# Kernel optimization log

Hardware: AMD Instinct MI355X
Metric: run time of the kernel (lower is better)

The kernel has to match this reference:

```python
"""Hybrid decoder trunk: DEPTH layers, each a single pre-RMSNorm mixer sub-layer with three
parallel causal token mixers fed by ONE combined input projection:
  A) differential attention (two softmax maps per head, difference weighted by learned lambda),
  B) native sparse attention (compressed / gathered top-k selected blocks / sliding window, gated),
  C) multi-scale causal pooling mixer (trailing means over 2/4/8/16 positions minus the token).
Each mixer output is multiplied by a SiLU gate path (Mamba-block style widening), projected to
D_MODEL, the three branches are merged with per-channel sigmoid gates computed from the normalised
input, then one output projection is added to the residual stream.
Input  x: (BATCH, SEQ, D_MODEL) float32.  Output: (BATCH, SEQ, D_MODEL).
"""
import math
import jax, jax.numpy as jnp
from jax import lax
import numpy as np

D_MODEL = 1024
BATCH = 2
SEQ = 8192
DEPTH = 2

BRANCH_WIDTH = D_MODEL // 2
A_DK = 64
A_DV = 2 * A_DK
A_HEADS = BRANCH_WIDTH // A_DV
A_QK = A_HEADS * 2 * A_DK
B_DK = 64
B_DV = 64
B_HEADS = BRANCH_WIDTH // B_DV
B_GROUPS = 2
B_HPG = B_HEADS // B_GROUPS
CMP_LEN = 32
CMP_STRIDE = 16
SLC_LEN = 64
SLC_TOPK = 16
WIN = 512
PHI_HIDDEN = 256
N_NSA_BRANCH = 3
C_WIDTH = BRANCH_WIDTH
C_WINDOWS = (2, 4, 8, 16)
C_GROUPS = len(C_WINDOWS)
C_GDIM = C_WIDTH // C_GROUPS
N_BRANCH = 3

Q_BLOCK = 128
EPS = 1e-6
NEG_INF = -1e30
BIG = 1e30

SPLIT_SIZES = (A_QK, A_QK, BRANCH_WIDTH, BRANCH_WIDTH,
               B_HEADS * B_DK, N_NSA_BRANCH * 2 * B_GROUPS * B_DK,
               B_HEADS * N_NSA_BRANCH, BRANCH_WIDTH,
               C_WIDTH, C_WIDTH,
               N_BRANCH * D_MODEL)
N_IN = sum(SPLIT_SIZES)


def rms_norm(x, g):
    xf = x.astype(jnp.float32)
    y = xf * lax.rsqrt(jnp.mean(xf * xf, axis=-1, keepdims=True) + EPS)
    return (y * g.astype(jnp.float32)).astype(x.dtype)


def diff_attention(q, k, v, lam):
    Bn, H, _, S, dk = q.shape
    dv = v.shape[-1]
    scale = dk ** -0.5
    key_pos = jnp.arange(S)

    def block(i):
        q0 = i * Q_BLOCK
        qb = lax.dynamic_slice_in_dim(q, q0, Q_BLOCK, axis=3)
        sc = jnp.einsum('bhmqd,bhmkd->bhmqk', qb, k).astype(jnp.float32) * scale
        qpos = q0 + jnp.arange(Q_BLOCK)
        mask = key_pos[None, :] <= qpos[:, None]
        p = jax.nn.softmax(jnp.where(mask, sc, NEG_INF), axis=-1)
        w = p[:, :, 0] - lam * p[:, :, 1]
        return jnp.einsum('bhqk,bhkd->bhqd', w.astype(v.dtype), v)

    out = lax.map(block, jnp.arange(S // Q_BLOCK))
    return out.transpose(1, 2, 0, 3, 4).reshape(Bn, H, S, dv)


def compress_blocks(kv, pos, w1, w2):
    S, d = kv.shape[2], kv.shape[3]
    nc = (S - CMP_LEN) // CMP_STRIDE + 1
    idx = np.arange(nc)[:, None] * CMP_STRIDE + np.arange(CMP_LEN)[None, :]
    blocks = kv[:, :, idx] + pos
    flat = blocks.reshape(blocks.shape[0], blocks.shape[1], nc, CMP_LEN * d)
    return jax.nn.silu(flat @ w1) @ w2


def overlap_matrix(S):
    nc = (S - CMP_LEN) // CMP_STRIDE + 1
    ns = S // SLC_LEN
    cs = np.arange(nc) * CMP_STRIDE
    ce = cs + CMP_LEN
    ss = np.arange(ns) * SLC_LEN
    se = ss + SLC_LEN
    ov = np.clip(np.minimum(ce[:, None], se[None, :]) - np.maximum(cs[:, None], ss[None, :]), 0, None)
    return jnp.asarray(ov / CMP_LEN, dtype=jnp.float32)


def nsa_attention(q, k_cmp, v_cmp, k_slc, v_slc, k_win_pad, v_win_pad, gates):
    Bn, G, Hg, S, dk = q.shape
    nc = k_cmp.shape[2]
    ns = k_slc.shape[2]
    topk = min(SLC_TOPK, ns)
    scale = dk ** -0.5
    ov = overlap_matrix(S)
    cmp_end = jnp.arange(nc) * CMP_STRIDE + CMP_LEN - 1
    blk = jnp.arange(ns)
    bi = jnp.arange(Bn)[:, None, None, None]
    gi = jnp.arange(G)[None, :, None, None]

    def block(i):
        q0 = i * Q_BLOCK
        qb = lax.dynamic_slice_in_dim(q, q0, Q_BLOCK, axis=3)
        gb = lax.dynamic_slice_in_dim(gates, q0, Q_BLOCK, axis=3)
        qpos = q0 + jnp.arange(Q_BLOCK)
        sc = jnp.einsum('bghqd,bgnd->bghqn', qb, k_cmp).astype(jnp.float32) * scale
        cmask = cmp_end[None, :] <= qpos[:, None]
        has_cmp = jnp.any(cmask, axis=-1)[:, None].astype(jnp.float32)
        p_cmp = jax.nn.softmax(jnp.where(cmask, sc, NEG_INF), axis=-1) * has_cmp
        o_cmp = jnp.einsum('bghqn,bgnd->bghqd', p_cmp.astype(v_cmp.dtype), v_cmp)
        imp = jnp.einsum('bghqn,ns->bgqs', p_cmp, ov)
        cur = (qpos // SLC_LEN)[:, None]
        forced = (blk[None, :] == 0) | (blk[None, :] == cur) | (blk[None, :] == cur - 1)
        imp = jnp.where(forced, BIG, imp)
        imp = jnp.where(blk[None, :] > cur, NEG_INF, imp)
        _, idx = lax.top_k(imp, topk)
        kb = k_slc[bi, gi, idx]
        vb = v_slc[bi, gi, idx]
        tok = idx[..., None] * SLC_LEN + jnp.arange(SLC_LEN)
        smask = (tok <= qpos[:, None, None])[:, :, None]
        ss = jnp.einsum('bghqd,bgqnld->bghqnl', qb, kb).astype(jnp.float32) * scale
        ss = jnp.where(smask, ss, NEG_INF)
        ps = jax.nn.softmax(ss.reshape(ss.shape[:4] + (-1,)), axis=-1).reshape(ss.shape)
        o_slc = jnp.einsum('bghqnl,bgqnld->bghqd', ps.astype(vb.dtype), vb)
        kw = lax.dynamic_slice_in_dim(k_win_pad, q0, Q_BLOCK + WIN, axis=2)
        vw = lax.dynamic_slice_in_dim(v_win_pad, q0, Q_BLOCK + WIN, axis=2)
        kpos = q0 - WIN + jnp.arange(Q_BLOCK + WIN)
        wmask = ((kpos[None, :] <= qpos[:, None]) & (kpos[None, :] > qpos[:, None] - WIN)
                 & (kpos[None, :] >= 0))
        sw = jnp.einsum('bghqd,bgkd->bghqk', qb, kw).astype(jnp.float32) * scale
        pw = jax.nn.softmax(jnp.where(wmask, sw, NEG_INF), axis=-1)
        o_win = jnp.einsum('bghqk,bgkd->bghqd', pw.astype(vw.dtype), vw)
        return gb[..., 0:1] * o_cmp + gb[..., 1:2] * o_slc + gb[..., 2:3] * o_win

    out = lax.map(block, jnp.arange(S // Q_BLOCK))
    return out.transpose(1, 2, 3, 0, 4, 5).reshape(Bn, G, Hg, S, -1)


def pool_mixer(u, w_grp, scale):
    Bn, S, C = u.shape
    ug = u.reshape(Bn, S, C_GROUPS, C_GDIM).astype(jnp.float32)
    cs = jnp.pad(jnp.cumsum(ug, axis=1), ((0, 0), (1, 0), (0, 0), (0, 0)))
    t = jnp.arange(S)
    means = []
    for g, w in enumerate(C_WINDOWS):
        start = jnp.maximum(t + 1 - w, 0)
        cnt = (t + 1 - start).astype(jnp.float32)
        means.append((cs[:, 1:, g] - cs[:, start, g]) / cnt[None, :, None])
    pooled = (jnp.stack(means, axis=2) - ug).astype(u.dtype)
    y = jnp.einsum('bsgc,gcd->bsgd', pooled, w_grp)
    return y.reshape(Bn, S, C) * scale


def setup_inputs(seed: int = 0) -> dict:
    key = jax.random.key(seed)
    ks = jax.random.split(key, 20)
    L, D = DEPTH, D_MODEL
    nrm = lambda k, shape, s: jax.random.normal(k, shape, jnp.float32) * s
    return {
        'x': nrm(ks[0], (BATCH, SEQ, D), 1.0),
        'norm_g': 1.0 + nrm(ks[1], (L, D), 0.1),
        'w_in': nrm(ks[2], (L, D, N_IN), D ** -0.5),
        'a_q_g': 1.0 + nrm(ks[3], (L, A_DK), 0.1),
        'a_k_g': 1.0 + nrm(ks[4], (L, A_DK), 0.1),
        'a_lam': nrm(ks[5], (L, 4, A_DK), 0.1),
        'a_subln_g': 1.0 + nrm(ks[6], (L, A_DV), 0.1),
        'b_q_g': 1.0 + nrm(ks[7], (L, B_DK), 0.1),
        'b_k_g': 1.0 + nrm(ks[8], (L, N_NSA_BRANCH, B_DK), 0.1),
        'b_cmp_pos': nrm(ks[9], (L, 2, CMP_LEN, B_DK), 0.1),
        'b_phi_w1': nrm(ks[10], (L, 2, CMP_LEN * B_DK, PHI_HIDDEN), (CMP_LEN * B_DK) ** -0.5),
        'b_phi_w2': nrm(ks[11], (L, 2, PHI_HIDDEN, B_DK), PHI_HIDDEN ** -0.5),
        'c_w': nrm(ks[12], (L, C_GROUPS, C_GDIM, C_GDIM), C_GDIM ** -0.5),
        'c_scale': 1.0 + nrm(ks[13], (L, C_WIDTH), 0.1),
        'w_branch': nrm(ks[14], (L, N_BRANCH, BRANCH_WIDTH, D), BRANCH_WIDTH ** -0.5),
        'w_out': nrm(ks[15], (L, D, D), D ** -0.5),
    }


def reference(x, norm_g, w_in, a_q_g, a_k_g, a_lam, a_subln_g, b_q_g, b_k_g, b_cmp_pos,
              b_phi_w1, b_phi_w2, c_w, c_scale, w_branch, w_out):
    Bn, S, D = x.shape
    split_at = [int(v) for v in np.cumsum(SPLIT_SIZES)[:-1]]
    for l in range(DEPTH):
        h = rms_norm(x, norm_g[l])
        z = h @ w_in[l]
        aq, ak, av, ag, bq, bkv, bbg, bg, cu, cg, mg = jnp.split(z, split_at, axis=-1)

        qa = rms_norm(aq.reshape(Bn, S, A_HEADS, 2, A_DK), a_q_g[l]).transpose(0, 2, 3, 1, 4)
        ka = rms_norm(ak.reshape(Bn, S, A_HEADS, 2, A_DK), a_k_g[l]).transpose(0, 2, 3, 1, 4)
        va = av.reshape(Bn, S, A_HEADS, A_DV).transpose(0, 2, 1, 3)
        lam_init = 0.8 - 0.6 * math.exp(-0.3 * l)
        lp = a_lam[l].astype(jnp.float32)
        lam = jnp.exp(jnp.sum(lp[0] * lp[1])) - jnp.exp(jnp.sum(lp[2] * lp[3])) + lam_init
        oa = diff_attention(qa, ka, va, lam).transpose(0, 2, 1, 3)
        oa = (rms_norm(oa, a_subln_g[l]) * (1.0 - lam_init)).reshape(Bn, S, BRANCH_WIDTH)
        ya = (oa * jax.nn.silu(ag)) @ w_branch[l, 0]

        qb = rms_norm(bq.reshape(Bn, S, B_GROUPS, B_HPG, B_DK), b_q_g[l]).transpose(0, 2, 3, 1, 4)
        kv = bkv.reshape(Bn, S, N_NSA_BRANCH, 2, B_GROUPS, B_DK).transpose(2, 3, 0, 4, 1, 5)
        gates = jax.nn.sigmoid(bbg.reshape(Bn, S, B_GROUPS, B_HPG, N_NSA_BRANCH)).transpose(0, 2, 3, 1, 4)
        k_cmp = rms_norm(compress_blocks(kv[0, 0], b_cmp_pos[l, 0], b_phi_w1[l, 0], b_phi_w2[l, 0]), b_k_g[l, 0])
        v_cmp = compress_blocks(kv[0, 1], b_cmp_pos[l, 1], b_phi_w1[l, 1], b_phi_w2[l, 1])
        ns = S // SLC_LEN
        k_slc = rms_norm(kv[1, 0], b_k_g[l, 1]).reshape(Bn, B_GROUPS, ns, SLC_LEN, B_DK)
        v_slc = kv[1, 1].reshape(Bn, B_GROUPS, ns, SLC_LEN, B_DV)
        pad = ((0, 0), (0, 0), (WIN, 0), (0, 0))
        k_win = jnp.pad(rms_norm(kv[2, 0], b_k_g[l, 2]), pad)
        v_win = jnp.pad(kv[2, 1], pad)
        ob = nsa_attention(qb, k_cmp, v_cmp, k_slc, v_slc, k_win, v_win, gates)
        ob = ob.transpose(0, 3, 1, 2, 4).reshape(Bn, S, BRANCH_WIDTH)
        yb = (ob * jax.nn.silu(bg)) @ w_branch[l, 1]

        oc = pool_mixer(cu, c_w[l], c_scale[l])
        yc = (oc * jax.nn.silu(cg)) @ w_branch[l, 2]

        g = jax.nn.sigmoid(mg.reshape(Bn, S, N_BRANCH, D))
        merged = g[:, :, 0] * ya + g[:, :, 1] * yb + g[:, :, 2] * yc
        x = x + merged @ w_out[l]
    return x
```

## Files before the change

kernel.hip:

```cpp
#include <hip/hip_runtime.h>
#include <hip/hip_cooperative_groups.h>
#include <stdint.h>
#include <stdio.h>
namespace cg = cooperative_groups;

#ifndef MK_ONE_LAUNCH
#define MK_ONE_LAUNCH 1
#endif

typedef unsigned short bf16_t;
typedef __attribute__((ext_vector_type(8))) short bf16x8;
typedef __attribute__((ext_vector_type(4))) short s16x4;
typedef __attribute__((ext_vector_type(16))) float f32x16;
typedef __attribute__((ext_vector_type(2))) __bf16 bf2_t;
typedef __attribute__((ext_vector_type(2))) float f2_t;
typedef __attribute__((ext_vector_type(4))) unsigned u32x4;

#define DI __device__ __forceinline__
#define MFMA32(a, b, c) __builtin_amdgcn_mfma_f32_32x32x16_bf16((a), (b), (c), 0, 0, 0)

constexpr int T_TOK = 16384, SEQ = 8192, DM = 1024, NIN = 7960;
constexpr float EPS = 1e-6f;
constexpr float QSCALE = 0.125f * 1.4426950408889634f;

// ... 30 lines not shown
constexpr size_t OFF_KC = OFF_GC + SZ_512;
constexpr size_t OFF_VCT = OFF_KC + (size_t)4 * 512 * 64 * 2;
constexpr size_t WS_END = OFF_VCT + (size_t)4 * 512 * 64 * 2;
constexpr size_t OFF_BAR = WS_END;
constexpr size_t WS_TOTAL = OFF_BAR + 16384;
constexpr size_t OFF_MERGED = OFF_QA;

constexpr int SMEM_BYTES = 75776;

struct Params {
  const float* x; const float* norm_g; const float* w_in; const float* a_q_g; const float* a_k_g; const float* a_lam;
  const float* a_subln_g; const float* b_q_g; const float* b_k_g; const float* b_cmp_pos; const float* b_phi_w1;
  const float* b_phi_w2; const float* c_w; const float* c_scale; const float* w_branch; const float* w_out;
  float* out; char* ws;
};

DI int tidx() { int t = (int)__builtin_amdgcn_workitem_id_x(); asm volatile("" : "+v"(t)); return t; }
DI unsigned pk2(float a, float b) { f2_t v = {a, b}; return __builtin_bit_cast(unsigned, __builtin_convertvector(v, bf2_t)); }
DI bf16_t f2bf(float a) { return (bf16_t)(pk2(a, 0.f) & 0xffffu); }
DI float bf2f(bf16_t b) { return __uint_as_float(((unsigned)b) << 16); }
DI float bflo(unsigned u) { return __uint_as_float(u << 16); }
DI float bfhi(unsigned u) { return __uint_as_float(u & 0xffff0000u); }
DI int crow(int i, int hh) { return (i & 3) + 8 * (i >> 2) + 4 * hh; }
DI float fast_exp2(float x) { return __builtin_amdgcn_exp2f(x); }
DI float sigmoidf_(float v) { return __builtin_amdgcn_rcpf(1.f + __expf(-v)); }
DI float siluf_(float v) { return v * __builtin_amdgcn_rcpf(1.f + __expf(-v)); }
DI f32x16 zero16() { f32x16 z; _Pragma("unroll") for (int i = 0; i < 16; ++i) z[i] = 0.f; return z; }
DI bf16x8 pack8(const f32x16& x, int s) {
  u32x4 p;
  p[0] = pk2(x[8 * s + 0], x[8 * s + 1]); p[1] = pk2(x[8 * s + 2], x[8 * s + 3]);
  p[2] = pk2(x[8 * s + 4], x[8 * s + 5]); p[3] = pk2(x[8 * s + 6], x[8 * s + 7]);
  return __builtin_bit_cast(bf16x8, p);
}
DI bf16x8 ld_vfrag(const bf16_t* p) {
  s16x4 lo = *(const s16x4*)p, hi = *(const s16x4*)(p + 8);
  return __builtin_shufflevector(lo, hi, 0, 1, 2, 3, 4, 5, 6, 7);
}

DI int win_src_col(int c, int& nvalid) {
  nvalid = 64;
  if (c < 40) return c * 64;
  if (c < 52) return 2560 + (c - 40) * 64;
  if (c < 60) return 3352 + (c - 52) * 64;
  if (c < 68) return 3864 + (c - 60) * 64;
  if (c < 76) return 4376 + (c - 68) * 64;
  if (c == 76) { nvalid = 24; return 3328; }
  if (c == 77) { nvalid = 0; return 0; }
  return 4888 + (c - 78) * 64;
}

template <int KT>
DI void tconv(const float* src, int ld, int nvalid, bf16_t* dst, int ldd, float* sm) {
  const int tid = tidx();
  __syncthreads();
  const int n = tid & 63, kb = tid >> 6;
  float v[KT / 4];
#pragma unroll
  for (int i = 0; i < KT / 4; ++i) v[i] = (n < nvalid) ? src[(size_t)(i * 4 + kb) * ld + n] : 0.f;
#pragma unroll
  for (int i = 0; i < KT / 4; ++i) sm[(i * 4 + kb) * 65 + n] = v[i];
  __syncthreads();
  const int nn = tid >> 2, kq = (tid & 3) * (KT / 4);
  u32x4* d = (u32x4*)(dst + (size_t)nn * ldd + kq);
#pragma unroll
  for (int q = 0; q < KT / 32; ++q) {
    u32x4 o;
#pragma unroll
    for (int i = 0; i < 4; ++i) o[i] = pk2(sm[(kq + 8 * q + 2 * i) * 65 + nn], sm[(kq + 8 * q + 2 * i + 1) * 65 + nn]);
    d[q] = o;
  }
}

constexpr int PREP_WIN = 126 * 4, PREP_WB = 96, PREP_WO = 64, PREP_W1 = 64, PREP_W2 = 2, PREP_CW = 8, PREP_B1 = 32;
constexpr int PREP_L = PREP_WIN + PREP_WB + PREP_WO + PREP_W1 + PREP_W2 + PREP_CW + PREP_B1;

DI void prep_tile(const Params& p, int idx, char* smem) {
  float* sm = (float*)smem;
  const int l = idx / PREP_L;
  int t = idx % PREP_L;
  char* ws = p.ws;
  if (t < PREP_WIN) {
    int c = t >> 2, kp = t & 3, nv; int sc = win_src_col(c, nv);
    tconv<256>(p.w_in + (size_t)l * DM * NIN + (size_t)kp * 256 * NIN + sc, NIN, nv,
               (bf16_t*)(ws + OFF_WIN + l * SZ_WIN_L) + (size_t)c * 64 * 1024 + kp * 256, 1024, sm);
    return;
  }
  t -= PREP_WIN;
  if (t < PREP_WB) {
    int br = t / 32, rem = t % 32, nc = rem >> 1, kp = rem & 1;
    tconv<256>(p.w_branch + ((size_t)(l * 3 + br) * 512 + kp * 256) * 1024 + nc * 64, 1024, 64,
               (bf16_t*)(ws + OFF_WB + l * SZ_WB_L) + ((size_t)br * 1024 + nc * 64) * 512 + kp * 256, 512, sm);
    return;
  }
  t -= PREP_WB;
  if (t < PREP_WO) {
    int nc = t >> 2, kp = t & 3;
    tconv<256>(p.w_out + ((size_t)l * 1024 + kp * 256) * 1024 + nc * 64, 1024, 64,
               (bf16_t*)(ws + OFF_WO + l * SZ_WO_L) + (size_t)nc * 64 * 1024 + kp * 256, 1024, sm);
    return;
  }
  t -= PREP_WO;
  if (t < PREP_W1) {
    int j = t >> 5, rem = t & 31, nc = rem >> 3, kp = rem & 7;
    tconv<256>(p.b_phi_w1 + ((size_t)(l * 2 + j) * 2048 + kp * 256) * 256 + nc * 64, 256, 64,
               (bf16_t*)(ws + OFF_W1 + l * SZ_W1_L) + ((size_t)j * 256 + nc * 64) * 2048 + kp * 256, 2048, sm);
    return;
  }
  t -= PREP_W1;
  if (t < PREP_W2) {
    int j = t;
    tconv<256>(p.b_phi_w2 + (size_t)(l * 2 + j) * 256 * 64, 64, 64,
               (bf16_t*)(ws + OFF_W2 + l * SZ_W2_L) + (size_t)j * 64 * 256, 256, sm);
    return;
  }
  t -= PREP_W2;
  if (t < PREP_CW) {
    int g = t >> 1, nc = t & 1;
    tconv<128>(p.c_w + ((size_t)(l * 4 + g) * 128) * 128 + nc * 64, 128, 64,
               (bf16_t*)(ws + OFF_CW + l * SZ_CW_L) + ((size_t)g * 128 + nc * 64) * 128, 128, sm);
    return;
  }
  t -= PREP_CW;
  {
    const int j = t >> 4, n0 = (t & 15) * 16;
    const int tid = tidx(), n = n0 + (tid & 15), kg = tid >> 4;
    const float* pos = p.b_cmp_pos + (size_t)(l * 2 + j) * 2048;
    const float* w1 = p.b_phi_w1 + (size_t)(l * 2 + j) * 2048 * 256;
    float a0 = 0.f, a1 = 0.f, a2 = 0.f, a3 = 0.f;
#pragma unroll 4
    for (int i = 0; i < 128; i += 4) {
      const int k = kg + 16 * i;
      a0 += pos[k] * w1[(size_t)k * 256 + n];
      a1 += pos[k + 16] * w1[(size_t)(k + 16) * 256 + n];
      a2 += pos[k + 32] * w1[(size_t)(k + 32) * 256 + n];
      a3 += pos[k + 48] * w1[(size_t)(k + 48) * 256 + n];
    }
    __syncthreads();
    sm[tid] = (a0 + a1) + (a2 + a3);
    __syncthreads();
    if (tid < 16) {
      float s = 0.f;
#pragma unroll
      for (int g = 0; g < 16; ++g) s += sm[g * 16 + tid];
      ((float*)(ws + OFF_B1))[(l * 2 + j) * 256 + n0 + tid] = s;
    }
  }
}

DI void norm_tile(const Params& p, int l, int tile) {
  const float* xin = l == 0 ? p.x : p.out;
  const int lane = tidx() & 63, wave = tidx() >> 6;
  bf16_t* H = (bf16_t*)(p.ws + OFF_H);
  const float* g = p.norm_g + l * DM;
  const int row0 = tile * 16 + wave * 4;
  float4 v[4][4];
#pragma unroll
  for (int rr = 0; rr < 4; ++rr) {
    const float4* xr = (const float4*)(xin + (size_t)(row0 + rr) * DM);
#pragma unroll
    for (int i = 0; i < 4; ++i) v[rr][i] = xr[i * 64 + lane];
  }
  float4 gg[4];
#pragma unroll
  for (int i = 0; i < 4; ++i) gg[i] = ((const float4*)g)[i * 64 + lane];
#pragma unroll
  for (int rr = 0; rr < 4; ++rr) {
    float ss = 0.f;
#pragma unroll
    for (int i = 0; i < 4; ++i) ss += v[rr][i].x * v[rr][i].x + v[rr][i].y * v[rr][i].y + v[rr][i].z * v[rr][i].z + v[rr][i].w * v[rr][i].w;
#pragma unroll
    for (int o = 32; o >= 1; o >>= 1) ss += __shfl_xor(ss, o);
    const float rinv = rsqrtf(ss * (1.f / DM) + EPS);
#pragma unroll
    for (int i = 0; i < 4; ++i) {
      uint2 o; o.x = pk2(v[rr][i].x * rinv * gg[i].x, v[rr][i].y * rinv * gg[i].y);
      o.y = pk2(v[rr][i].z * rinv * gg[i].z, v[rr][i].w * rinv * gg[i].w);
      *(uint2*)(H + (size_t)(row0 + rr) * DM + (i * 64 + lane) * 4) = o;
    }
  }
}

#define RAW_BARRIER() do { asm volatile("s_waitcnt lgkmcnt(0)" ::: "memory"); __builtin_amdgcn_s_barrier(); } while (0)
DI void glds16(const bf16_t* g, char* l) {
  unsigned keep;
  const unsigned dst = __builtin_amdgcn_readfirstlane((unsigned)(size_t)l);
  asm volatile("s_mov_b32 %0, m0\n\ts_mov_b32 m0, %2\n\ts_nop 0\n\tglobal_load_lds_dwordx4 %1, off\n\ts_mov_b32 m0, %0"
               : "=&s"(keep) : "v"(g), "s"(dst) : "memory");
}
template <int MT>
DI void gemm_slice(char* __restrict__ dst, const char* __restrict__ src, bool issue, const bf16_t* const (&gA)[MT],
                   const bf16_t* const (&gB)[2], int ko, int wbA, int wbB, int offA, int offB, int hh, int sw,
                   f32x16 (&acc)[MT][2]) {
  bf16x8 fa[2][MT], fb[2][2];
#pragma unroll
  for (int s = 0; s < 2; ++s) {
    const int pc = ((2 * s + hh) ^ sw) * 16;
    fb[s][0] = *(const bf16x8*)(src + offB + pc);
    fb[s][1] = *(const bf16x8*)(src + offB + 2048 + pc);
#pragma unroll
    for (int mt = 0; mt < MT; ++mt) fa[s][mt] = *(const bf16x8*)(src + offA + mt * 2048 + pc);
  }
  __builtin_amdgcn_sched_barrier(0);
  if (issue) {
#pragma unroll
    for (int i = 0; i < MT; ++i) glds16(gA[i] + ko, dst + wbA + i * 1024);
#pragma unroll
    for (int i = 0; i < 2; ++i) glds16(gB[i] + ko, dst + wbB + i * 1024);
  }
  __builtin_amdgcn_sched_barrier(0);
#pragma unroll
  for (int s = 0; s < 2; ++s)
#pragma unroll
    for (int mt = 0; mt < MT; ++mt) {
      acc[mt][0] = MFMA32(fa[s][mt], fb[s][0], acc[mt][0]);
      acc[mt][1] = MFMA32(fa[s][mt], fb[s][1], acc[mt][1]);
    }
}

template <int NST, int MT>
DI void gemm_nt(const bf16_t* __restrict__ A, int lda, int rowmax, const bf16_t* __restrict__ B, int ldb, int K,
                f32x16 (&acc)[MT][2], char* smem) {
  constexpr int ABYTES = MT * 4096, STAGE = ABYTES + 8192;
  const int tid = tidx(), lane = tid & 63, wave = tid >> 6, r = lane & 31, hh = lane >> 5, wm = wave >> 1, wn = wave & 1;
  const bf16_t* gA[MT]; const bf16_t* gB[2];
#pragma unroll
  for (int i = 0; i < MT; ++i) {
    const int rl = (wave * MT + i) * 16 + (lane >> 2);
    const int c = (lane & 3) ^ ((rl >> 2) & 3);
    const int ar = rl < rowmax ? rl : rowmax;
    gA[i] = A + (size_t)ar * lda + c * 8;
  }
#pragma unroll
  for (int i = 0; i < 2; ++i) {
    const int rl = (wave * 2 + i) * 16 + (lane >> 2);
    const int c = (lane & 3) ^ ((rl >> 2) & 3);
    gB[i] = B + (size_t)rl * ldb + c * 8;
  }
  const int wv = __builtin_amdgcn_readfirstlane(wave);
  const int wbA = wv * (MT * 1024), wbB = ABYTES + wv * 2048;
  const int nk = K >> 5;
  const int sw = (r >> 2) & 3;
  const int offA = (wm * 32 * MT + r) * 64, offB = ABYTES + (wn * 64 + r) * 64;
  __syncthreads();
#pragma unroll
  for (int s = 0; s < NST - 1; ++s)
    if (s < nk) {
      char* sb = smem + s * STAGE;
#pragma unroll
      for (int i = 0; i < MT; ++i) glds16(gA[i] + s * 32, sb + wbA + i * 1024);
#pragma unroll
      for (int i = 0; i < 2; ++i) glds16(gB[i] + s * 32, sb + wbB + i * 1024);
    }
  constexpr int PER = MT + 2;
  for (int kt0 = 0; kt0 < nk; kt0 += NST) {
#pragma unroll
    for (int u = 0; u < NST; ++u) {
      const int kt = kt0 + u;
      if (kt < nk) {
        const int rem = nk - 1 - kt;
        if (NST >= 4 && rem >= 2) { if (PER == 4) asm volatile("s_waitcnt vmcnt(8)" ::: "memory"); else asm volatile("s_waitcnt vmcnt(12)" ::: "memory"); }
        else if (NST >= 3 && rem >= 1) { if (PER == 4) asm volatile("s_waitcnt vmcnt(4)" ::: "memory"); else asm volatile("s_waitcnt vmcnt(6)" ::: "memory"); }
        else asm volatile("s_waitcnt vmcnt(0)" ::: "memory");
        RAW_BARRIER();
        gemm_slice<MT>(smem + ((u + NST - 1) % NST) * STAGE, smem + u * STAGE, kt + NST - 1 < nk, gA, gB,
                       (kt + NST - 1) * 32, wbA, wbB, offA, offB, hh, sw, acc);
      }
    }
  }
}
template <int NST>
DI void gemm128_nt(const bf16_t* __restrict__ A, int lda, int rowmax, const bf16_t* __restrict__ B, int ldb, int K,
                   f32x16 (&acc)[2][2], char* smem) {
  gemm_nt<NST, 2>(A, lda, rowmax, B, ldb, K, acc, smem);
}

DI void store_row32(bf16_t* dst, const float (&v)[32]) {
#pragma unroll
  for (int q = 0; q < 4; ++q) {
    u32x4 u; u[0] = pk2(v[8 * q], v[8 * q + 1]); u[1] = pk2(v[8 * q + 2], v[8 * q + 3]);
    u[2] = pk2(v[8 * q + 4], v[8 * q + 5]); u[3] = pk2(v[8 * q + 6], v[8 * q + 7]);
    ((u32x4*)dst)[q] = u;
  }
}
DI void store_col32(bf16_t* dst, size_t stride, const float (&v)[32]) {
#pragma unroll
  for (int i = 0; i < 32; ++i) dst[(size_t)i * stride] = f2bf(v[i]);
}
DI void norm32(float (&v)[32], const float* gain, float scale) {
  float ss = 0.f;
#pragma unroll
  for (int i = 0; i < 32; ++i) ss += v[i] * v[i];
  ss += __shfl_xor(ss, 32);
  float rinv = rsqrtf(ss * (1.f / 64.f) + EPS) * scale;
#pragma unroll
  for (int i = 0; i < 32; ++i) v[i] = v[i] * rinv * gain[i];
}

DI void inproj_tile(const Params& p, int l, int rt, int ct, char* smem) {
  const int tid = tidx(), lane = tid & 63, wave = tid >> 6, r = lane & 31, hh = lane >> 5, wm = wave >> 1, wn = wave & 1;
  char* ws = p.ws;
  f32x16 acc[4][2];
#pragma unroll
  for (int a = 0; a < 4; ++a) for (int b = 0; b < 2; ++b) acc[a][b] = zero16();
  gemm_nt<3, 4>((const bf16_t*)(ws + OFF_H) + (size_t)rt * 256 * 1024, 1024, 255,
                (const bf16_t*)(ws + OFF_WIN + l * SZ_WIN_L) + (size_t)ct * 128 * 1024, 1024, 1024, acc, smem);
  __syncthreads();
  float* ep = (float*)smem + wave * (32 * 68);
  const int c = ct * 2 + wn;
#pragma unroll
  for (int mt = 0; mt < 4; ++mt) {
#pragma unroll
    for (int nt = 0; nt < 2; ++nt)
#pragma unroll
      for (int i = 0; i < 16; ++i) ep[crow(i, hh) * 68 + nt * 32 + r] = acc[mt][nt][i];
    __builtin_amdgcn_fence(__ATOMIC_RELEASE, "wavefront"); __builtin_amdgcn_wave_barrier(); __builtin_amdgcn_fence(__ATOMIC_ACQUIRE, "wavefront");
    float v[32];
#pragma unroll
    for (int q = 0; q < 8; ++q) {
      float4 f = *(const float4*)(ep + r * 68 + hh * 32 + q * 4);
      v[4 * q] = f.x; v[4 * q + 1] = f.y; v[4 * q + 2] = f.z; v[4 * q + 3] = f.w;
    }
    const int t = rt * 256 + wm * 128 + mt * 32 + r;
    const int b = t >> 13, s = t & (SEQ - 1);
    const int co = hh * 32;
    if (c < 8) {
      norm32(v, p.a_q_g + l * 64 + co, QSCALE);
      store_row32((bf16_t*)(ws + OFF_QA) + (size_t)t * 512 + c * 64 + co, v);
    } else if (c < 16) {
      norm32(v, p.a_k_g + l * 64 + co, 1.f);
      store_row32((bf16_t*)(ws + OFF_KA) + (size_t)t * 512 + (c - 8) * 64 + co, v);
// ... 352 lines not shown
    bf16_t* d0 = VTs + row * 72 + (cc >> 1) * 16 + (cc & 1) * 4;
    *(uint2*)d0 = make_uint2(rv[i][0], rv[i][1]); *(uint2*)(d0 + 8) = make_uint2(rv[i][2], rv[i][3]);
    bf16_t* d1 = d0 + 64 * 72;
    *(uint2*)d1 = make_uint2(rv[2 + i][0], rv[2 + i][1]); *(uint2*)(d1 + 8) = make_uint2(rv[2 + i][2], rv[2 + i][3]);
  }
}
DI f32x16 nsa_scores(const bf16_t* Ks, int ks, int r, int hh, const bf16x8 (&qf)[4], float init = 0.f) {
  f32x16 s;
#pragma unroll
  for (int i = 0; i < 16; ++i) s[i] = init;
#pragma unroll
  for (int k = 0; k < 4; ++k) {
    bf16x8 a = *(const bf16x8*)(Ks + (32 * ks + r) * 72 + k * 16 + hh * 8);
    s = MFMA32(a, qf[k], s);
  }
  return s;
}
DI void nsa_pv(const bf16_t* VTs, int ks, int r, int hh, const f32x16& pr, f32x16 (&o)[2]) {
#pragma unroll
  for (int sp = 0; sp < 2; ++sp) {
    bf16x8 pf = pack8(pr, sp);
#pragma unroll
    for (int dt = 0; dt < 2; ++dt) {
      bf16x8 vf = *(const bf16x8*)(VTs + (32 * dt + r) * 72 + 32 * ks + 16 * sp + 8 * hh);
      o[dt] = MFMA32(vf, pf, o[dt]);
    }
  }
}

DI void nsa_tile64_fast(const bf16_t* Ks, const bf16_t* VTs, int r, int hh, const bf16x8 (&qf)[4], float init,
                        f32x16 (&o)[2], float& lsum) {
  f32x16 sa, sb;
#pragma unroll
  for (int i = 0; i < 16; ++i) { sa[i] = init; sb[i] = init; }
#pragma unroll
  for (int k = 0; k < 4; ++k) {
    bf16x8 a1 = *(const bf16x8*)(Ks + r * 72 + k * 16 + hh * 8);
    bf16x8 a2 = *(const bf16x8*)(Ks + (32 + r) * 72 + k * 16 + hh * 8);
    sa = MFMA32(a1, qf[k], sa);
    sb = MFMA32(a2, qf[k], sb);
  }
  float la = 0.f, lb = 0.f;
#pragma unroll
  for (int i = 0; i < 16; ++i) { float pa = fast_exp2(sa[i]); sa[i] = pa; la += pa; }
#pragma unroll
  for (int i = 0; i < 16; ++i) { float pb = fast_exp2(sb[i]); sb[i] = pb; lb += pb; }
  lsum += la + lb;
#pragma unroll
  for (int sp = 0; sp < 2; ++sp) {
    bf16x8 pfa = pack8(sa, sp), pfb = pack8(sb, sp);
#pragma unroll
    for (int dt = 0; dt < 2; ++dt) {
      bf16x8 va = *(const bf16x8*)(VTs + (32 * dt + r) * 72 + 16 * sp + 8 * hh);
      bf16x8 vb = *(const bf16x8*)(VTs + (32 * dt + r) * 72 + 32 + 16 * sp + 8 * hh);
      o[dt] = MFMA32(va, pfa, o[dt]);
      o[dt] = MFMA32(vb, pfb, o[dt]);
    }
  }
}

DI void nsa_tile(const Params& p, int l, int bg, int qt, char* smem) {
  bf16_t* Ks = (bf16_t*)smem; bf16_t* VTs = Ks + 2 * 64 * 72;
  float* impm = (float*)(smem + 36864); float* impt = impm + 32 * 132;
  const int tid = tidx(), lane = tid & 63, wave = tid >> 6, r = lane & 31, hh = lane >> 5;
  char* ws = p.ws;
  const int b = bg >> 1, g = bg & 1;
  const int q0 = qt * 32, cur = q0 >> 6, ql = 8 * wave + (r & 7), q = q0 + ql, hd = r >> 3;
  const size_t tok = (size_t)b * SEQ + q;
  bf16x8 qf[4];
  {
    const bf16_t* qrow = (const bf16_t*)(ws + OFF_QB) + tok * 512 + g * 256 + hd * 64;
#pragma unroll
    for (int s = 0; s < 4; ++s) qf[s] = *(const bf16x8*)(qrow + s * 16 + hh * 8);
  }
  float gc, gs, gw;
  {
    const bf16_t* gp = (const bf16_t*)(ws + OFF_BGT) + tok * 32 + g * 12 + hd * 3;
    gc = bf2f(gp[0]); gs = bf2f(gp[1]); gw = bf2f(gp[2]);
  }
  __syncthreads();
  for (int i = tid; i < 2 * 32 * 132; i += 256) impm[i] = 0.f;
  const int ncb = 2 * qt + 1, nct = (ncb + 63) >> 6;
  const bf16_t* KCb = (const bf16_t*)(ws + OFF_KC) + (size_t)bg * 512 * 64;
  const bf16_t* VCTb = (const bf16_t*)(ws + OFF_VCT) + (size_t)bg * 64 * 512;
  float lc = 0.f;
  for (int kt = 0; kt < nct; ++kt) {
    const int n0 = kt * 64;
    __syncthreads();
    nsa_load_kv(Ks, VTs, KCb + (size_t)n0 * 64, VCTb + n0, 512, false);
    __syncthreads();
#pragma unroll
    for (int ks = 0; ks < 2; ++ks)
      if (n0 + 32 * ks < ncb) {
        f32x16 s = nsa_scores(Ks, ks, r, hh, qf);
#pragma unroll
        for (int i = 0; i < 16; ++i) {
          int n = n0 + 32 * ks + crow(i, hh);
          lc += (16 * n + 31 <= q) ? fast_exp2(s[i]) : 0.f;
        }
      }
  }
  lc += __shfl_xor(lc, 32);
  const float linv = lc > 0.f ? 1.f / lc : 0.f;
  f32x16 fin[2], oc[2];
  oc[0] = zero16(); oc[1] = zero16();
  for (int kt = 0; kt < nct; ++kt) {
    const int n0 = kt * 64;
    __syncthreads();
    nsa_load_kv(Ks, VTs, KCb + (size_t)n0 * 64, VCTb + n0, 512, true);
    __syncthreads();
#pragma unroll
    for (int ks = 0; ks < 2; ++ks)
      if (n0 + 32 * ks < ncb) {
        f32x16 s = nsa_scores(Ks, ks, r, hh, qf);
#pragma unroll
        for (int i = 0; i < 16; ++i) {
          int n = n0 + 32 * ks + crow(i, hh);
          s[i] = (16 * n + 31 <= q) ? fast_exp2(s[i]) * linv : 0.f;
        }
#pragma unroll
        for (int ig = 0; ig < 4; ++ig) {
          float tl = 0.5f * s[4 * ig + 3];
          float mn = s[4 * ig] + s[4 * ig + 1] + s[4 * ig + 2] + tl;
          mn += __shfl_xor(mn, 8); mn += __shfl_xor(mn, 16);
          tl += __shfl_xor(tl, 8); tl += __shfl_xor(tl, 16);
          if (hd == 0) {
            int sidx = (n0 >> 2) + 8 * ks + 2 * ig + hh;
            impm[ql * 132 + sidx] = mn;
            impt[ql * 132 + sidx + 1] = tl;
          }
        }
        nsa_pv(VTs, ks, r, hh, s, oc);
      }
  }
#pragma unroll
  for (int dt = 0; dt < 2; ++dt)
#pragma unroll
    for (int i = 0; i < 16; ++i) fin[dt][i] = gc * oc[dt][i];
  __syncthreads();
  unsigned long long mylo = 0ull, myhi = 0ull;
  if (cur <= 15) {
    mylo = (2ull << cur) - 1ull;
  } else {
    for (int qi = 0; qi < 8; ++qi) {
      const float* im = impm + (8 * wave + qi) * 132; const float* it = impt + (8 * wave + qi) * 132;
      const int s0 = lane, s1 = lane + 64;
      float v0 = im[s0] + it[s0], v1 = im[s1] + it[s1];
      unsigned k0 = (s0 >= 1 && s0 <= cur - 2) ? __float_as_uint(v0) + 1u : 0u;
      unsigned k1 = (s1 <= cur - 2) ? __float_as_uint(v1) + 1u : 0u;
      unsigned T = 0u;
      for (int bit = 31; bit >= 0; --bit) {
        unsigned cand = T | (1u << bit);
        int cnt = __popcll(__ballot(k0 >= cand)) + __popcll(__ballot(k1 >= cand));
        if (cnt >= 13) { T = cand; if (cnt == 13) break; }
      }
      unsigned long long g0 = __ballot(k0 > T), g1 = __ballot(k1 > T);
      unsigned long long e0 = __ballot(k0 == T), e1 = __ballot(k1 == T);
      int need = 13 - __popcll(g0) - __popcll(g1);
      while (need > 0 && e0) { unsigned long long lb = e0 & (~e0 + 1ull); g0 |= lb; e0 ^= lb; --need; }
      while (need > 0 && e1) { unsigned long long lb = e1 & (~e1 + 1ull); g1 |= lb; e1 ^= lb; --need; }
      g0 |= 1ull;
      if (cur - 1 < 64) g0 |= 1ull << (cur - 1); else g1 |= 1ull << (cur - 1 - 64);
      if (cur < 64) g0 |= 1ull << cur; else g1 |= 1ull << (cur - 64);
      if ((r & 7) == qi) { mylo = g0; myhi = g1; }
    }
  }
  {
    f32x16 os[2]; os[0] = zero16(); os[1] = zero16();
    float ls = 0.f;
    const bf16_t* KSb = (const bf16_t*)(ws + OFF_KS) + (size_t)bg * SEQ * 64;
    const bf16_t* VSTb = (const bf16_t*)(ws + OFF_VST) + (size_t)bg * 64 * SEQ;
    auto slc_compute = [&](int j, const bf16_t* KsP, const bf16_t* VTsP) {
      const bool mysel = (j < 64 ? (mylo >> j) : (myhi >> (j - 64))) & 1ull;
      if (__ballot(mysel) != 0ull) {
        if (j < cur) nsa_tile64_fast(KsP, VTsP, r, hh, qf, mysel ? 0.f : -1e30f, os, ls);
        else
#pragma unroll
        for (int ks = 0; ks < 2; ++ks) {
          const int kb = j * 64 + 32 * ks;
          if (kb <= q0 + 31) {
            f32x16 s = nsa_scores(KsP, ks, r, hh, qf, mysel ? 0.f : -1e30f);
            if (j == cur) {
#pragma unroll
              for (int i = 0; i < 16; ++i) {
                float pv = (kb + crow(i, hh) <= q) ? fast_exp2(s[i]) : 0.f;
                s[i] = pv; ls += pv;
              }
            } else {
              float la = 0.f, lb = 0.f;
#pragma unroll
              for (int i = 0; i < 16; i += 2) {
                float p1 = fast_exp2(s[i]), p2 = fast_exp2(s[i + 1]);
                s[i] = p1; s[i + 1] = p2; la += p1; lb += p2;
              }
              ls += la + lb;
            }
            nsa_pv(VTsP, ks, r, hh, s, os);
          }
        }
      }
    };
    u32x4 prk[4], prv[4];
    const int plr = tid >> 3, pcc = tid & 7;
    auto slc_issue = [&](int j) {
      const int j1 = (j + 1 <= cur) ? j + 1 : j;
#pragma unroll
      for (int i = 0; i < 2; ++i) {
        const int row = plr + 32 * i;
        prk[i] = *(const u32x4*)(KSb + ((size_t)j * 64 + row) * 64 + pcc * 8);
        prk[2 + i] = *(const u32x4*)(KSb + ((size_t)j1 * 64 + row) * 64 + pcc * 8);
        prv[i] = *(const u32x4*)(VSTb + (size_t)row * SEQ + j * 64 + pcc * 8);
        prv[2 + i] = *(const u32x4*)(VSTb + (size_t)row * SEQ + j1 * 64 + pcc * 8);
      }
    };
    slc_issue(0);
    for (int j = 0; j <= cur; j += 2) {
      const bool two = (j + 1 <= cur);
      __syncthreads();
#pragma unroll
      for (int i = 0; i < 2; ++i) {
        const int row = plr + 32 * i;
        *(u32x4*)(Ks + row * 72 + pcc * 8) = prk[i];
        *(u32x4*)(Ks + 64 * 72 + row * 72 + pcc * 8) = prk[2 + i];
        bf16_t* d0 = VTs + row * 72 + (pcc >> 1) * 16 + (pcc & 1) * 4;
        *(uint2*)d0 = make_uint2(prv[i][0], prv[i][1]); *(uint2*)(d0 + 8) = make_uint2(prv[i][2], prv[i][3]);
        bf16_t* d1 = d0 + 64 * 72;
        *(uint2*)d1 = make_uint2(prv[2 + i][0], prv[2 + i][1]); *(uint2*)(d1 + 8) = make_uint2(prv[2 + i][2], prv[2 + i][3]);
      }
      __syncthreads();
      if (j + 2 <= cur) slc_issue(j + 2);
      __builtin_amdgcn_sched_barrier(0);
      slc_compute(j, Ks, VTs);
      if (two) slc_compute(j + 1, Ks + 64 * 72, VTs + 64 * 72);
    }
    ls += __shfl_xor(ls, 32);
    const float cs = gs / ls;
#pragma unroll
    for (int dt = 0; dt < 2; ++dt)
#pragma unroll
      for (int i = 0; i < 16; ++i) fin[dt][i] += cs * os[dt][i];
  }
  {
    f32x16 ow[2]; ow[0] = zero16(); ow[1] = zero16();
    float lw = 0.f;
    const bf16_t* KWb = (const bf16_t*)(ws + OFF_KW) + (size_t)bg * SEQ * 64;
    const bf16_t* VWTb = (const bf16_t*)(ws + OFF_VWT) + (size_t)bg * 64 * SEQ;
    const int lo = q0 - 511;
    const int kt_lo = (lo > 0 ? lo : 0) >> 6;
    auto win_compute = [&](int kt, const bf16_t* KsP, const bf16_t* VTsP) {
      const int qw0f = q0 + 8 * wave;
      if (kt * 64 + 63 <= qw0f && kt * 64 > qw0f + 7 - 512) { nsa_tile64_fast(KsP, VTsP, r, hh, qf, 0.f, ow, lw); return; }
#pragma unroll
      for (int ks = 0; ks < 2; ++ks) {
        const int kb = kt * 64 + 32 * ks;
        if (kb <= q0 + 31 && kb + 31 > q0 - 512) {
          f32x16 s = nsa_scores(KsP, ks, r, hh, qf);
          const int qw0 = q0 + 8 * wave;
          if (kb + 31 <= qw0 && kb > qw0 + 7 - 512) {
            float la = 0.f, lb = 0.f;
#pragma unroll
            for (int i = 0; i < 16; i += 2) {
              float p1 = fast_exp2(s[i]), p2 = fast_exp2(s[i + 1]);
              s[i] = p1; s[i + 1] = p2; la += p1; lb += p2;
            }
            lw += la + lb;
          } else {
#pragma unroll
            for (int i = 0; i < 16; ++i) {
              int key = kb + crow(i, hh);
              float pv = (key <= q && key > q - 512) ? fast_exp2(s[i]) : 0.f;
              s[i] = pv; lw += pv;
            }
          }
          nsa_pv(VTsP, ks, r, hh, s, ow);
        }
      }
    };
    for (int kt = kt_lo; kt <= cur; kt += 2) {
      const bool two = (kt + 1 <= cur);
      __syncthreads();
      const int kt1 = two ? kt + 1 : kt;
      nsa_load_kv2(Ks, VTs, KWb + (size_t)kt * 64 * 64, VWTb + kt * 64, KWb + (size_t)kt1 * 64 * 64, VWTb + kt1 * 64, SEQ);
      __syncthreads();
      win_compute(kt, Ks, VTs);
      if (two) win_compute(kt + 1, Ks + 64 * 72, VTs + 64 * 72);
    }
    lw += __shfl_xor(lw, 32);
    const float cw = gw / lw;
#pragma unroll
    for (int dt = 0; dt < 2; ++dt)
#pragma unroll
      for (int i = 0; i < 16; ++i) fin[dt][i] += cw * ow[dt][i];
  }
  bf16_t* gb = (bf16_t*)(ws + OFF_GB) + tok * 512 + g * 256 + hd * 64;
#pragma unroll
  for (int dt = 0; dt < 2; ++dt)
#pragma unroll
    for (int ig = 0; ig < 4; ++ig) {
      const int dv = 32 * dt + 8 * ig + 4 * hh;
      uint2 gate = *(const uint2*)(gb + dv);
      float y0 = fin[dt][4 * ig + 0] * bflo(gate.x), y1 = fin[dt][4 * ig + 1] * bfhi(gate.x);
      float y2 = fin[dt][4 * ig + 2] * bflo(gate.y), y3 = fin[dt][4 * ig + 3] * bfhi(gate.y);
      *(uint2*)(gb + dv) = make_uint2(pk2(y0, y1), pk2(y2, y3));
    }
}

DI void merge_tile(const Params& p, int l, int rt, int ct, char* smem) {
  const int tid = tidx(), lane = tid & 63, wave = tid >> 6, r = lane & 31, hh = lane >> 5, wm = wave >> 1, wn = wave & 1;
  char* ws = p.ws;
  f32x16 mg[2][2];
#pragma unroll
  for (int a = 0; a < 2; ++a) for (int b = 0; b < 2; ++b) mg[a][b] = zero16();
  const bf16_t* H = (const bf16_t*)(ws + OFF_H) + (size_t)rt * 128 * 1024;
  const bf16_t* WIN = (const bf16_t*)(ws + OFF_WIN + l * SZ_WIN_L) + (size_t)4992 * 1024;
  const bf16_t* WB = (const bf16_t*)(ws + OFF_WB + l * SZ_WB_L);
#pragma unroll 1
  for (int br = 0; br < 3; ++br) {
    unsigned* gst = (unsigned*)(smem + 36864) + tid;
    {
      f32x16 acc[2][2];
#pragma unroll
      for (int a = 0; a < 2; ++a) for (int b = 0; b < 2; ++b) acc[a][b] = zero16();
      gemm128_nt<2>(H, 1024, 127, WIN + ((size_t)br * 1024 + ct * 128) * 1024, 1024, 1024, acc, smem);
#pragma unroll
      for (int a = 0; a < 2; ++a)
#pragma unroll
        for (int b = 0; b < 2; ++b)
#pragma unroll
          for (int i = 0; i < 8; ++i) gst[((a * 2 + b) * 8 + i) * 256] = pk2(sigmoidf_(acc[a][b][2 * i]), sigmoidf_(acc[a][b][2 * i + 1]));
    }
    {
      f32x16 acc[2][2];
#pragma unroll
      for (int a = 0; a < 2; ++a) for (int b = 0; b < 2; ++b) acc[a][b] = zero16();
      const bf16_t* U = (const bf16_t*)(ws + (br == 0 ? OFF_GA : (br == 1 ? OFF_GB : OFF_GC))) + (size_t)rt * 128 * 512;
      gemm128_nt<2>(U, 512, 127, WB + ((size_t)br * 1024 + ct * 128) * 512, 512, 512, acc, smem);
#pragma unroll
      for (int a = 0; a < 2; ++a)
#pragma unroll
        for (int b = 0; b < 2; ++b)
#pragma unroll
          for (int i = 0; i < 8; ++i) {
            const unsigned gv = gst[((a * 2 + b) * 8 + i) * 256];
            mg[a][b][2 * i] += bflo(gv) * acc[a][b][2 * i];
            mg[a][b][2 * i + 1] += bfhi(gv) * acc[a][b][2 * i + 1];
          }
    }
  }
  bf16_t* M = (bf16_t*)(ws + OFF_MERGED);
#pragma unroll
  for (int a = 0; a < 2; ++a)
#pragma unroll
    for (int b = 0; b < 2; ++b)
#pragma unroll
      for (int i = 0; i < 16; ++i) {
        const int row = rt * 128 + wm * 64 + a * 32 + crow(i, hh), col = ct * 128 + wn * 64 + b * 32 + r;
        M[(size_t)row * 1024 + col] = f2bf(mg[a][b][i]);
      }
}

DI void outproj_tile(const Params& p, int l, int rt, int ct, char* smem) {
  const int tid = tidx(), lane = tid & 63, wave = tid >> 6, r = lane & 31, hh = lane >> 5, wm = wave >> 1, wn = wave & 1;
  char* ws = p.ws;
  f32x16 acc[4][2];
#pragma unroll
  for (int a = 0; a < 4; ++a) for (int b = 0; b < 2; ++b) acc[a][b] = zero16();
  gemm_nt<3, 4>((const bf16_t*)(ws + OFF_MERGED) + (size_t)rt * 256 * 1024, 1024, 255,
                (const bf16_t*)(ws + OFF_WO + l * SZ_WO_L) + (size_t)ct * 128 * 1024, 1024, 1024, acc, smem);
  const float* xin = l == 0 ? p.x : p.out;
#pragma unroll
  for (int a = 0; a < 4; ++a)
#pragma unroll
    for (int b = 0; b < 2; ++b) {
      const size_t base = (size_t)(rt * 256 + wm * 128 + a * 32) * 1024 + ct * 128 + wn * 64 + b * 32 + r;
      float xv[16];
#pragma unroll
      for (int i = 0; i < 16; ++i) xv[i] = xin[base + (size_t)crow(i, hh) * 1024];
      __builtin_amdgcn_sched_barrier(0);
#pragma unroll
      for (int i = 0; i < 16; ++i) p.out[base + (size_t)crow(i, hh) * 1024] = xv[i] + acc[a][b][i];
    }
}

DI unsigned xb_ld(unsigned* p) { return __hip_atomic_load(p, __ATOMIC_RELAXED, __HIP_MEMORY_SCOPE_AGENT); }
DI unsigned xb_add(unsigned* p, unsigned v) { return __hip_atomic_fetch_add(p, v, __ATOMIC_RELAXED, __HIP_MEMORY_SCOPE_AGENT); }
DI void grid_barrier(unsigned* ctr, unsigned target) {
  asm volatile("s_waitcnt vmcnt(0)" ::: "memory");
  __syncthreads();
  if (tidx() == 0) {
    __builtin_amdgcn_fence(__ATOMIC_RELEASE, "agent");
    asm volatile("s_waitcnt vmcnt(0)" ::: "memory");
    xb_add(ctr, 1u);
    unsigned spins = 0;
    while (xb_ld(ctr) < target && spins < (1u << 22)) { __builtin_amdgcn_s_sleep(2); ++spins; }
    __builtin_amdgcn_fence(__ATOMIC_ACQUIRE, "agent");
    asm volatile("s_waitcnt vmcnt(0)" ::: "memory");
  }
  __syncthreads();
}

DI void xcd_barrier(unsigned* bar, unsigned xcc, const volatile int* xinfo, unsigned k) {
  asm volatile("s_waitcnt vmcnt(0)" ::: "memory");
  __syncthreads();
  if (tidx() == 0) {
    const unsigned nloc = (unsigned)xinfo[2], nx = (unsigned)xinfo[3];
    unsigned* xsub = bar + 512 + 64 * xcc; unsigned* xgen = bar + 1536 + 64 * xcc;
    unsigned* top = bar + 2560; unsigned* topgen = bar + 2624;
    const unsigned old = xb_add(xsub, 1u);
    unsigned spins = 0;
    if (old + 1u == k * nloc) {
      __builtin_amdgcn_fence(__ATOMIC_RELEASE, "agent");
      asm volatile("s_waitcnt vmcnt(0)" ::: "memory");
      const unsigned og = xb_add(top, 1u);
      if (og + 1u == k * nx) xb_add(topgen, 1u);
      else while (xb_ld(topgen) < k && spins < (1u << 22)) { __builtin_amdgcn_s_sleep(1); ++spins; }
      __builtin_amdgcn_fence(__ATOMIC_ACQUIRE, "agent");
      xb_add(xgen, 1u);
      asm volatile("s_waitcnt vmcnt(0)" ::: "memory");
    } else {
      while (xb_ld(xgen) < k && spins < (1u << 22)) { __builtin_amdgcn_s_sleep(1); ++spins; }
      __builtin_amdgcn_fence(__ATOMIC_ACQUIRE, "agent");
      asm volatile("s_waitcnt vmcnt(0)" ::: "memory");
    }
  }
  __syncthreads();
}

DI float wave_sum(float v) {
#pragma unroll
  for (int o = 32; o >= 1; o >>= 1) v += __shfl_xor(v, o);
  return v;
}

template <int PH>
DI void run_phase(const Params& p, int l, char* smem) {
  const int G = gridDim.x, bid = blockIdx.x;
  if (PH == 0) {
    const int nprep = l == 0 ? 2 * PREP_L : 0;
    for (int t = bid; t < nprep + 1024; t += G) {
      if (t < nprep) prep_tile(p, t, smem); else norm_tile(p, l, t - nprep);
    }
  } else if (PH == 1) {
    const int xcd = bid & 7, slot = bid >> 3, nslot = G >> 3;
    for (int st = xcd; st < 8 * 5; st += 8) {
      const int str = st & 7, stc = st >> 3;
      for (int s = slot; s < 64; s += nslot) {
        const int rt = str * 8 + (s & 7), ct = stc * 8 + (s >> 3);
        if (ct < 39) inproj_tile(p, l, rt, ct, smem);
      }
    }
  } else if (PH == 2) {
    const float lam_init = 0.8f - 0.6f * __expf(-0.3f * (float)l);
    const int lane = tidx() & 63;
    const float* lp = p.a_lam + l * 256;
    const float d1 = wave_sum(lp[lane] * lp[64 + lane]), d2 = wave_sum(lp[128 + lane] * lp[192 + lane]);
    const float lam = __expf(d1) - __expf(d2) + lam_init;
    if (G == 512) {
      const int bin = bid;
      unsigned long long ilo = 0ull, ihi = 0ull; int nit = 0;
      auto push = [&](int bh, int c) {
        const unsigned long long e = (unsigned long long)(bh | ((c - 1) << 3));
        if (nit < 6) ilo |= e << (10 * nit); else ihi |= e << (10 * (nit - 6));
        ++nit;
      };
      if (bin < 32) {
        push(bin & 7, 86 + (bin >> 3));
      } else if (bin < 344) {
        const int i = bin - 32; push(i & 7, 128 - (i >> 3)); push(i & 7, 4 + (i >> 3));
      } else if (bin < 496) {
        const int i = bin - 344; push(i & 7, 85 - (i >> 3)); push(i & 7, 47 + (i >> 3));
      } else if (bin < 500) {
        const int n = bin - 496; push(2 * n, 66); push(2 * n + 1, 66);
      } else {
        const int n = bin - 500;
        if (n < 8) {
          for (int k = 0; k < 3; ++k) { const int m = 3 * n + k; push(m >> 2, 43 + (m & 3)); }
        } else {
          for (int k = 0; k < 2; ++k) { const int m = 24 + 2 * (n - 8) + k; push(m >> 2, 43 + (m & 3)); }
          for (int k = 0; k < 6; ++k) { const int s = 6 * (n - 8) + k; push(s & 7, 1 + (s >> 3)); }
        }
      }
      for (int k = 0; k < nit; ++k) {
        const int e = (int)(((k < 6 ? ilo >> (10 * k) : ihi >> (10 * (k - 6)))) & 1023ull);
        diff_tile(p, l, (e & 7) >> 2, e & 3, e >> 3, lam, lam_init, smem);
      }
      if (bin < 32) compress_tile(p, l, bin, smem);
      pool_tile(p, l, bin >> 2, bin & 3, smem);
    } else {
      for (int t = bid; t < 512; t += G) {
        const int bh = t & 7, pp = (t >> 3) & 63;
        diff_tile(p, l, bh >> 2, bh & 3, 127 - pp, lam, lam_init, smem);
        diff_tile(p, l, bh >> 2, bh & 3, pp, lam, lam_init, smem);
      }
      const int b2 = (bid + G - (512 % G)) % G;
      for (int t = b2; t < 32; t += G) compress_tile(p, l, t, smem);
      const int b3 = (b2 + G - (32 % G)) % G;
// ... 130 lines not shown
```

Before: 2.292 ms.

## Rework norm loads, drop top-k early exit, keep merge gates in registers

The RMSNorm tile now loads and reduces one row at a time instead of preloading four rows, which lowers register pressure but gives up load batching. The radix-select loop for top-k block selection no longer exits early on an exact count, so it always runs all 32 bits. In the merge tile the sigmoid gates stay in registers instead of going through shared memory, and the GEMM template argument changes from 2 to 4, likely a deeper pipeline or different staging. These are several unrelated tweaks that trade registers against memory traffic and control flow.

New measurement: 2.244 ms. -2.1%, faster.

```diff
diff --git a/kernel.hip b/kernel.hip
--- a/kernel.hip
+++ b/kernel.hip
@@ -206,30 +206,20 @@
   const int lane = tidx() & 63, wave = tidx() >> 6;
   bf16_t* H = (bf16_t*)(p.ws + OFF_H);
   const float* g = p.norm_g + l * DM;
-  const int row0 = tile * 16 + wave * 4;
-  float4 v[4][4];
-#pragma unroll
   for (int rr = 0; rr < 4; ++rr) {
-    const float4* xr = (const float4*)(xin + (size_t)(row0 + rr) * DM);
-#pragma unroll
-    for (int i = 0; i < 4; ++i) v[rr][i] = xr[i * 64 + lane];
-  }
-  float4 gg[4];
-#pragma unroll
-  for (int i = 0; i < 4; ++i) gg[i] = ((const float4*)g)[i * 64 + lane];
-#pragma unroll
-  for (int rr = 0; rr < 4; ++rr) {
-    float ss = 0.f;
-#pragma unroll
-    for (int i = 0; i < 4; ++i) ss += v[rr][i].x * v[rr][i].x + v[rr][i].y * v[rr][i].y + v[rr][i].z * v[rr][i].z + v[rr][i].w * v[rr][i].w;
+    int row = tile * 16 + wave * 4 + rr;
+    const float4* xr = (const float4*)(xin + (size_t)row * DM);
+    float4 v[4]; float ss = 0.f;
+#pragma unroll
+    for (int i = 0; i < 4; ++i) { v[i] = xr[i * 64 + lane]; ss += v[i].x * v[i].x + v[i].y * v[i].y + v[i].z * v[i].z + v[i].w * v[i].w; }
 #pragma unroll
     for (int o = 32; o >= 1; o >>= 1) ss += __shfl_xor(ss, o);
-    const float rinv = rsqrtf(ss * (1.f / DM) + EPS);
+    float rinv = rsqrtf(ss * (1.f / DM) + EPS);
 #pragma unroll
     for (int i = 0; i < 4; ++i) {
-      uint2 o; o.x = pk2(v[rr][i].x * rinv * gg[i].x, v[rr][i].y * rinv * gg[i].y);
-      o.y = pk2(v[rr][i].z * rinv * gg[i].z, v[rr][i].w * rinv * gg[i].w);
-      *(uint2*)(H + (size_t)(row0 + rr) * DM + (i * 64 + lane) * 4) = o;
+      float4 gg = ((const float4*)g)[i * 64 + lane];
+      uint2 o; o.x = pk2(v[i].x * rinv * gg.x, v[i].y * rinv * gg.y); o.y = pk2(v[i].z * rinv * gg.z, v[i].w * rinv * gg.w);
+      *(uint2*)(H + (size_t)row * DM + (i * 64 + lane) * 4) = o;
     }
   }
 }
@@ -888,7 +878,7 @@
       for (int bit = 31; bit >= 0; --bit) {
         unsigned cand = T | (1u << bit);
         int cnt = __popcll(__ballot(k0 >= cand)) + __popcll(__ballot(k1 >= cand));
-        if (cnt >= 13) { T = cand; if (cnt == 13) break; }
+        if (cnt >= 13) T = cand;
       }
       unsigned long long g0 = __ballot(k0 > T), g1 = __ballot(k1 > T);
       unsigned long long e0 = __ballot(k0 == T), e1 = __ballot(k1 == T);
@@ -1052,32 +1042,32 @@
   const bf16_t* WB = (const bf16_t*)(ws + OFF_WB + l * SZ_WB_L);
 #pragma unroll 1
   for (int br = 0; br < 3; ++br) {
-    unsigned* gst = (unsigned*)(smem + 36864) + tid;
+    unsigned gpk[2][2][8];
     {
       f32x16 acc[2][2];
 #pragma unroll
       for (int a = 0; a < 2; ++a) for (int b = 0; b < 2; ++b) acc[a][b] = zero16();
-      gemm128_nt<2>(H, 1024, 127, WIN + ((size_t)br * 1024 + ct * 128) * 1024, 1024, 1024, acc, smem);
+      gemm128_nt<4>(H, 1024, 127, WIN + ((size_t)br * 1024 + ct * 128) * 1024, 1024, 1024, acc, smem);
 #pragma unroll
       for (int a = 0; a < 2; ++a)
 #pragma unroll
         for (int b = 0; b < 2; ++b)
 #pragma unroll
-          for (int i = 0; i < 8; ++i) gst[((a * 2 + b) * 8 + i) * 256] = pk2(sigmoidf_(acc[a][b][2 * i]), sigmoidf_(acc[a][b][2 * i + 1]));
+          for (int i = 0; i < 8; ++i) gpk[a][b][i] = pk2(sigmoidf_(acc[a][b][2 * i]), sigmoidf_(acc[a][b][2 * i + 1]));
     }
     {
       f32x16 acc[2][2];
 #pragma unroll
       for (int a = 0; a < 2; ++a) for (int b = 0; b < 2; ++b) acc[a][b] = zero16();
       const bf16_t* U = (const bf16_t*)(ws + (br == 0 ? OFF_GA : (br == 1 ? OFF_GB : OFF_GC))) + (size_t)rt * 128 * 512;
-      gemm128_nt<2>(U, 512, 127, WB + ((size_t)br * 1024 + ct * 128) * 512, 512, 512, acc, smem);
+      gemm128_nt<4>(U, 512, 127, WB + ((size_t)br * 1024 + ct * 128) * 512, 512, 512, acc, smem);
 #pragma unroll
       for (int a = 0; a < 2; ++a)
 #pragma unroll
         for (int b = 0; b < 2; ++b)
 #pragma unroll
           for (int i = 0; i < 8; ++i) {
-            const unsigned gv = gst[((a * 2 + b) * 8 + i) * 256];
+            const unsigned gv = gpk[a][b][i];
             mg[a][b][2 * i] += bflo(gv) * acc[a][b][2 * i];
             mg[a][b][2 * i + 1] += bfhi(gv) * acc[a][b][2 * i + 1];
           }
```
